# Kernel tuning notes

Measured on AMD Instinct MI355X. Metric: run time of the kernel, lower is better.

## Reference

```python
"""One inference step (1 layer) of a hybrid streaming encoder with parallel head groups.

Layer (pre-RMSNorm, plain residual adds, macaron):
  x = x + 0.5 * SwiGLU_1(rmsnorm(x))
  h = rmsnorm(x); u = h @ w_in   (single combined projection, columns split among head groups)
     GLA head group (4 heads, dk=64, dv=128): per-token causal gated linear attention,
         S_t = diag(a_t) S_{t-1} + k_t^T v_t,  o_t = q_t S_t,  a_t = sigmoid(low-rank(h_t))^(1/16)
         evaluated in blocks of CHUNK positions; per-head RMSNorm; swish output gate
     short-conv group (512 channels): B * causal_depthwise_conv3(C * h_c)
  x = x + concat([gla, conv]) @ w_out
  x = x + 0.5 * SwiGLU_2(rmsnorm(x))
final rmsnorm. 16 learned meta tokens are prepended to the prompt streams and dropped from y_prompt.

Inputs:
  x_prompt   (BATCH, SEQ, D_MODEL)       first frames of new streams (positions 0..SEQ-1)
  x_sample   (DEC_BATCH, DEC_SEQ, D_MODEL) next frames of running streams (positions PAST_LEN..)
  state_gla  (DEPTH, DEC_BATCH, N_GLA_HEADS, GLA_DK, GLA_DV)  carried GLA matrix state
  cache_conv (DEPTH, DEC_BATCH, CONV_W-1, D_CONV)              last 2 conv-input rows
  weights (leading DEPTH axis), meta (N_META, D_MODEL), norm_final (D_MODEL,)
Outputs (tuple):
  y_prompt        (BATCH, SEQ, D_MODEL)
  y_sample        (DEC_BATCH, DEC_SEQ, D_MODEL)
  new_state_gla_p (DEPTH, BATCH, N_GLA_HEADS, GLA_DK, GLA_DV)
  new_conv_p      (DEPTH, BATCH, CONV_W-1, D_CONV)
  new_state_gla_s (DEPTH, DEC_BATCH, N_GLA_HEADS, GLA_DK, GLA_DV)
  new_conv_s      (DEPTH, DEC_BATCH, CONV_W-1, D_CONV)
"""
import jax, jax.numpy as jnp
from jax import lax

D_MODEL = 1024
BATCH = 32
SEQ = 2048
DEPTH = 1
DEC_BATCH = 32
DEC_SEQ = 64

CHUNK = 64
N_META = 16
D_MIX = D_MODEL
D_GLA = D_MIX // 2
N_GLA_HEADS = 4
GLA_DV = D_GLA // N_GLA_HEADS
GLA_DK = GLA_DV // 2
D_GLA_K = N_GLA_HEADS * GLA_DK
GATE_RANK = 16
GATE_TAU = 16.0
D_CONV = D_MIX - D_GLA
CONV_W = 3
D_FF = 2816
EPS = 1e-6

SPLIT_POINTS = (
    D_GLA_K,
    2 * D_GLA_K,
    2 * D_GLA_K + D_GLA,
    2 * D_GLA_K + 2 * D_GLA,
    2 * D_GLA_K + 2 * D_GLA + GATE_RANK,
    2 * D_GLA_K + 2 * D_GLA + GATE_RANK + D_CONV,
    2 * D_GLA_K + 2 * D_GLA + GATE_RANK + 2 * D_CONV,
)
D_IN = 2 * D_GLA_K + 2 * D_GLA + GATE_RANK + 3 * D_CONV


def rms_norm(x, g):
    xf = x.astype(jnp.float32)
    y = xf * lax.rsqrt(jnp.mean(xf * xf, axis=-1, keepdims=True) + EPS)
    return (y * g.astype(jnp.float32)).astype(x.dtype)


def swiglu_ffn(x, w_up, w_down):
    gate, up = jnp.split(x @ w_up, 2, axis=-1)
    return (jax.nn.silu(gate) * up) @ w_down


def gla_blocked(q, k, v, log_a, s0, block):
    '''Per-token gated linear attention recurrence evaluated block by block.
    q, k, log_a: (B, L, H, DK) float32; v: (B, L, H, DV); s0: (B, H, DK, DV); L % block == 0.
    Returns o (B, L, H, DV) and final state (B, H, DK, DV).'''
    b, l, h, _ = q.shape
    dv = v.shape[-1]
    n = l // block

    def to_blocks(t):
        return jnp.moveaxis(t.reshape(b, n, block, h, t.shape[-1]), 1, 0)

    causal = jnp.tril(jnp.ones((block, block), dtype=bool))[None, :, :, None, None]

    def step(s, inp):
        qc, kc, vc, lc = inp
        g = jnp.cumsum(lc, axis=1)
        g_last = g[:, -1]
        diff = jnp.where(causal, g[:, :, None] - g[:, None, :], -jnp.inf)
        att = jnp.einsum('bihd,bjhd,bijhd->bijh', qc, kc, jnp.exp(diff))
        o_intra = jnp.einsum('bijh,bjhv->bihv', att, vc)
        o_inter = jnp.einsum('bihk,bhkv->bihv', qc * jnp.exp(g), s)
        s_new = jnp.exp(g_last)[..., None] * s + jnp.einsum(
            'bjhk,bjhv->bhkv', kc * jnp.exp(g_last[:, None] - g), vc)
        return s_new, o_intra + o_inter

    s_fin, o = lax.scan(step, s0, (to_blocks(q), to_blocks(k), to_blocks(v), to_blocks(log_a)))
    return jnp.moveaxis(o, 0, 1).reshape(b, l, h, dv), s_fin


def token_mix(h, s_gla, conv_buf, w_in, w_a2, b_a, g_head, w_conv, w_out):
    '''h: (B, L, D_MODEL) normalised; s_gla: (B, H, DK, DV); conv_buf: (B, CONV_W-1, D_CONV).'''
    b, l, _ = h.shape
    f32 = jnp.float32
    q, k, v, r, a_lr, gate_b, gate_c, hc = jnp.split(h @ w_in, SPLIT_POINTS, axis=-1)

    log_a = jax.nn.log_sigmoid((a_lr @ w_a2 + b_a).astype(f32)) / GATE_TAU
    qh = q.astype(f32).reshape(b, l, N_GLA_HEADS, GLA_DK) * GLA_DK ** -0.5
    kh = k.astype(f32).reshape(b, l, N_GLA_HEADS, GLA_DK)
    vh = v.astype(f32).reshape(b, l, N_GLA_HEADS, GLA_DV)
    lah = log_a.reshape(b, l, N_GLA_HEADS, GLA_DK)
    pad = (-l) % CHUNK
    front = lambda t: jnp.pad(t, ((0, 0), (pad, 0), (0, 0), (0, 0)))
    o, s_new = gla_blocked(front(qh), front(kh), front(vh), front(lah), s_gla.astype(f32), CHUNK)
    o = o[:, pad:]
    o = o * lax.rsqrt(jnp.mean(o * o, axis=-1, keepdims=True) + EPS) * g_head.astype(f32)
    o_gla = (o.reshape(b, l, D_GLA) * jax.nn.silu(r.astype(f32))).astype(h.dtype)

    u = gate_c * hc
    u_ext = jnp.concatenate([conv_buf.astype(u.dtype), u], axis=1)
    conv = sum(w_conv[i] * u_ext[:, i:i + l] for i in range(CONV_W))
    o_conv = gate_b * conv
    new_buf = u_ext[:, -(CONV_W - 1):]

    y = jnp.concatenate([o_gla, o_conv], axis=-1) @ w_out
    return y, s_new, new_buf


def layer(x, s_gla, conv_buf, n1, wu1, wd1, n2, w_in, w_a2, b_a, g_head, w_conv, w_out, n3, wu2, wd2):
    x = x + 0.5 * swiglu_ffn(rms_norm(x, n1), wu1, wd1)
    y, s_new, c_new = token_mix(rms_norm(x, n2), s_gla, conv_buf, w_in, w_a2, b_a, g_head, w_conv, w_out)
    x = x + y
    x = x + 0.5 * swiglu_ffn(rms_norm(x, n3), wu2, wd2)
    return x, s_new, c_new


def setup_inputs(seed: int = 0) -> dict:
    key = jax.random.key(seed)
    ks = jax.random.split(key, 20)
    f32 = jnp.float32
    nrm = lambda kk, shape, scale: jax.random.normal(kk, shape, f32) * scale
    gain = lambda kk, shape: 1.0 + 0.01 * jax.random.normal(kk, shape, f32)
    return {
        'x_prompt': nrm(ks[0], (BATCH, SEQ, D_MODEL), 1.0),
        'x_sample': nrm(ks[1], (DEC_BATCH, DEC_SEQ, D_MODEL), 1.0),
        'state_gla': nrm(ks[2], (DEPTH, DEC_BATCH, N_GLA_HEADS, GLA_DK, GLA_DV), 1.0),
        'cache_conv': nrm(ks[3], (DEPTH, DEC_BATCH, CONV_W - 1, D_CONV), 1.0),
        'meta': nrm(ks[4], (N_META, D_MODEL), 1.0),
        'norm_ffn1': gain(ks[5], (DEPTH, D_MODEL)),
        'w_up1': nrm(ks[6], (DEPTH, D_MODEL, 2 * D_FF), D_MODEL ** -0.5),
        'w_down1': nrm(ks[7], (DEPTH, D_FF, D_MODEL), D_FF ** -0.5),
        'norm_mix': gain(ks[8], (DEPTH, D_MODEL)),
        'w_in': nrm(ks[9], (DEPTH, D_MODEL, D_IN), D_MODEL ** -0.5),
        'w_a2': nrm(ks[10], (DEPTH, GATE_RANK, D_GLA_K), GATE_RANK ** -0.5),
        'b_a': nrm(ks[11], (DEPTH, D_GLA_K), 0.1),
        'g_head': gain(ks[12], (DEPTH, GLA_DV)),
        'w_conv': nrm(ks[13], (DEPTH, CONV_W, D_CONV), CONV_W ** -0.5),
        'w_out': nrm(ks[14], (DEPTH, D_MIX, D_MODEL), D_MIX ** -0.5),
        'norm_ffn2': gain(ks[15], (DEPTH, D_MODEL)),
        'w_up2': nrm(ks[16], (DEPTH, D_MODEL, 2 * D_FF), D_MODEL ** -0.5),
        'w_down2': nrm(ks[17], (DEPTH, D_FF, D_MODEL), D_FF ** -0.5),
        'norm_final': gain(ks[18], (D_MODEL,)),
    }


def reference(x_prompt, x_sample, state_gla, cache_conv, meta, norm_ffn1, w_up1, w_down1,
              norm_mix, w_in, w_a2, b_a, g_head, w_conv, w_out, norm_ffn2, w_up2, w_down2,
              norm_final):
    bp = x_prompt.shape[0]
    meta_b = jnp.broadcast_to(meta.astype(x_prompt.dtype)[None], (bp, N_META, D_MODEL))
    xp = jnp.concatenate([meta_b, x_prompt], axis=1)
    xs = x_sample
    s0_p = jnp.zeros((bp, N_GLA_HEADS, GLA_DK, GLA_DV), jnp.float32)
    c0_p = jnp.zeros((bp, CONV_W - 1, D_CONV), x_prompt.dtype)
    sp_l, cp_l, ss_l, cs_l = [], [], [], []
    for i in range(DEPTH):
        lw = (norm_ffn1[i], w_up1[i], w_down1[i], norm_mix[i], w_in[i], w_a2[i], b_a[i],
              g_head[i], w_conv[i], w_out[i], norm_ffn2[i], w_up2[i], w_down2[i])
        xp, sp, cp = layer(xp, s0_p, c0_p, *lw)
        xs, ss, cs = layer(xs, state_gla[i], cache_conv[i], *lw)
        sp_l.append(sp.astype(state_gla.dtype))
        cp_l.append(cp.astype(cache_conv.dtype))
        ss_l.append(ss.astype(state_gla.dtype))
        cs_l.append(cs.astype(cache_conv.dtype))
    y_prompt = rms_norm(xp[:, N_META:], norm_final)
    y_sample = rms_norm(xs, norm_final)
    return (y_prompt, y_sample, jnp.stack(sp_l), jnp.stack(cp_l), jnp.stack(ss_l), jnp.stack(cs_l))
```

## Files before the change

kernel.hip:

```cpp
#include <hip/hip_runtime.h>
#include <hip/hip_cooperative_groups.h>
#include <cstdio>
#include <cstdint>
namespace cg = cooperative_groups;
namespace pg8 {
#define PG8_LAS __attribute__((address_space(3)))
typedef unsigned short bf16_t;
typedef short bf16x8 __attribute__((ext_vector_type(8)));
typedef float f32x4 __attribute__((ext_vector_type(4)));
typedef unsigned u32x4 __attribute__((ext_vector_type(4)));
constexpr int BM = 256, BK = 64, HALF = 128, HTB = HALF * BK * 2  , STAGE_BYTES = 8 * HTB, NXCD = 8, WGM = 8;

__host__ __device__ __forceinline__ int lds_byte(int r, int c) { const int st = (r >> 4) * 2 + (c >> 5), rr = r & 15, cc = c & 31, ob = rr * 64 + cc * 2; return st * 1024 + (ob ^ (((ob >> 9) & 1) << 5)); }
__host__ __device__ __forceinline__ void stage_rc(int b, int& R, int& C) { const int st = b / 1024, sb = b % 1024, swz = sb ^ (((sb >> 9) & 1) << 5); R = (st >> 1) * 16 + swz / 64; C = (st & 1) * 32 + (swz % 64) / 2; }
__host__ __device__ __forceinline__ int perm32(int rho) { const int n = rho >> 4, i = rho & 15; return 8 * (i >> 2) + 4 * n + (i & 3); }

struct Unit { int pm, pn; };
struct Gemm { const bf16_t* A; const bf16_t* Bt; int M, N, K; };

struct StaticOrder {
    int nM, nN, nwg, G, c;
    __host__ __device__ void init(int M, int N, int G_, int c_) { nM = M / BM; nN = N / BM; nwg = nM * nN; G = G_; c = c_; }
    __host__ __device__ bool next(int i, Unit& u) const {
        const long L = (long)i * G + c; if (L >= nwg) return false;
// ... 61 lines not shown
    }
    for (;;) {
        const bool has_next = S.next(ui + 1, nxt);
        const char* nA = has_next ? (const char*)g.A + (size_t)nxt.pm * tstep : cA; const char* nB = has_next ? (const char*)g.Bt + (size_t)nxt.pn * tstep : cB;
        for (int t = 0; t < nt; t += 2) {
            const bool last = (t == nt - 2);
            const char* a1 = cA + (size_t)(t + 1) * kstep;
            const char* a2 = last ? nA : cA + (size_t)(t + 2) * kstep; const char* b2 = last ? nB : cB + (size_t)(t + 2) * kstep;
            const char* a3 = a2 + kstep; const char* b3 = b2 + kstep;
            if (last && has_next) S.a_ready(nxt);
            if constexpr (SP2) {
            PG8_LDB(B0, 0, 0); PG8_LDB(B1, 0, 1); PG8_SCHED; PG8_LDA(At, 0, 0); PG8_STAGE(PG8_SA(1, 1), a1 + hstep, voffA);
            PG8_WAIT_V(8); PG8_WAIT_L(0); PG8_BAR; PG8_MMA(0, 0, At, B0); PG8_MMA(0, 1, At, B1); PG8_BAR; PG8_SCHED;
            PG8_LDA(At, 0, 1); PG8_STAGE(PG8_SB(0, 0), b2, voffB); PG8_STAGE(PG8_SB(0, 1), b2 + hstep, voffB); PG8_STAGE(PG8_SA(0, 0), a2, voffA);
            PG8_WAIT_V(8); PG8_WAIT_L(0); PG8_BAR; PG8_MMA(1, 0, At, B0); PG8_MMA(1, 1, At, B1); PG8_BAR; PG8_SCHED;
            PG8_LDB(B0, 1, 0); PG8_LDB(B1, 1, 1); PG8_SCHED; PG8_LDA(At, 1, 0); PG8_STAGE(PG8_SA(0, 1), a2 + hstep, voffA);
            PG8_WAIT_V(8); PG8_WAIT_L(0); PG8_BAR; PG8_MMA(0, 0, At, B0); PG8_MMA(0, 1, At, B1); PG8_BAR; PG8_SCHED;
            PG8_LDA(At, 1, 1); PG8_STAGE(PG8_SB(1, 0), b3, voffB); PG8_STAGE(PG8_SB(1, 1), b3 + hstep, voffB); PG8_STAGE(PG8_SA(1, 0), a3, voffA);
            PG8_WAIT_V(8); PG8_WAIT_L(0); PG8_BAR; PG8_MMA(1, 0, At, B0); PG8_MMA(1, 1, At, B1); PG8_BAR; PG8_SCHED;
            } else {
            PG8_LDB(B0, 0, 0); PG8_SCHED; PG8_LDA(At, 0, 0); PG8_STAGE(PG8_SA(1, 1), a1 + hstep, voffA);
            PG8_WAIT_L(8); PG8_BAR; PG8_WAIT_L(0); PG8_MMA(0, 0, At, B0); PG8_BAR; PG8_SCHED;
            PG8_LDB(B1, 0, 1); PG8_STAGE(PG8_SB(0, 0), b2, voffB);
            PG8_BAR; PG8_WAIT_L(0); PG8_MMA(0, 1, At, B1); PG8_BAR;
            PG8_LDA(At, 0, 1); PG8_STAGE(PG8_SA(0, 0), a2, voffA);
            PG8_BAR; PG8_WAIT_L(0); PG8_MMA(1, 0, At, B0); PG8_BAR; PG8_SCHED;
            PG8_STAGE(PG8_SB(0, 1), b2 + hstep, voffB);
            PG8_WAIT_V(6); PG8_BAR; PG8_MMA(1, 1, At, B1); PG8_BAR;
            PG8_LDB(B0, 1, 0); PG8_SCHED; PG8_LDA(At, 1, 0); PG8_STAGE(PG8_SA(0, 1), a2 + hstep, voffA);
            PG8_WAIT_L(8); PG8_BAR; PG8_WAIT_L(0); PG8_MMA(0, 0, At, B0); PG8_BAR; PG8_SCHED;
            PG8_LDB(B1, 1, 1); PG8_STAGE(PG8_SB(1, 0), b3, voffB);
            PG8_BAR; PG8_WAIT_L(0); PG8_MMA(0, 1, At, B1); PG8_BAR;
            PG8_LDA(At, 1, 1); PG8_STAGE(PG8_SA(1, 0), a3, voffA);
            PG8_BAR; PG8_WAIT_L(0); PG8_MMA(1, 0, At, B0); PG8_BAR; PG8_SCHED;
            PG8_STAGE(PG8_SB(1, 1), b3 + hstep, voffB);
            PG8_WAIT_V(6); PG8_BAR; PG8_MMA(1, 1, At, B1); PG8_BAR;
            }
        }
        if constexpr (ALIGN_EPI) { if (wr == 0) PG8_BAR; }
        if constexpr (!Epi::AFTER_DRAIN) { E(acc, cur, wr, wc, fr, fq); S.done(cur); }
        if (!has_next) break;
#pragma unroll
        for (int a = 0; a < 2; ++a)
#pragma unroll
            for (int b = 0; b < 2; ++b)
#pragma unroll
                for (int m = 0; m < 4; ++m)
#pragma unroll
                    for (int n = 0; n < 2; ++n) acc[a][b][m][n] = (f32x4){0.f, 0.f, 0.f, 0.f};
        cur = nxt; cA = nA; cB = nB; ++ui;
        if constexpr (ALIGN_EPI) { if (wr == 1) PG8_BAR; }
    }
    PG8_WAIT_V(0);
    if constexpr (!ALIGN_EPI) { if (wr == 0) PG8_BAR; }
    PG8_BAR;
    if constexpr (Epi::AFTER_DRAIN) { E.fused(acc, cur, wr, wc, fr, fq, lds, wid, lane); S.done(cur); }
#undef PG8_SA
#undef PG8_SB
#undef PG8_STAGE
#undef PG8_LDA
#undef PG8_LDB
#undef PG8_MMA
#undef PG8_WAIT_V
#undef PG8_WAIT_L
#undef PG8_BAR
#undef PG8_SCHED
}
}
using pg8::bf16_t; using pg8::f32x4; using pg8::bf16x8; using pg8::u32x4; using pg8::Unit; using pg8::cvt_pk_bf16;
#define LAS __attribute__((address_space(3)))
typedef unsigned u32x2 __attribute__((ext_vector_type(2)));
typedef float f32x2 __attribute__((ext_vector_type(2)));
constexpr int DM = 1024, NBP = 32, SEQ = 2048, NMETA = 16, LP = SEQ + NMETA, NBS = 32, DSEQ = 64;
constexpr int MP = NBP * LP, MS = NBS * DSEQ, M = MP + MS;
constexpr int FF = 2816, NUP = 2 * FF, NIN = 3328, DIN = 3088;
constexpr int NH = 4, DK = 64, DV = 128;
constexpr float EPS = 1e-6f;
static_assert(M % 256 == 0, "M");
constexpr size_t OUT_YP = 0, OUT_YS = (size_t)NBP * SEQ * DM, OUT_SP = OUT_YS + (size_t)MS * DM, OUT_CP = OUT_SP + (size_t)NBP * NH * DK * DV,
                 OUT_SS = OUT_CP + (size_t)NBP * 2 * 512, OUT_CS = OUT_SS + (size_t)NBS * NH * DK * DV, OUT_END = OUT_CS + (size_t)NBS * 2 * 512;
constexpr size_t MiB = 1u << 20;
constexpr size_t WS_SS = 0, SS_STRIDE = 512 * 1024;
constexpr size_t WS_WUP1 = 2 * MiB, WS_WDN1 = 13 * MiB, WS_WIN = 19 * MiB, WS_WOUT = 26 * MiB, WS_WUP2 = 28 * MiB, WS_WDN2 = 39 * MiB;
constexpr size_t WS_XB = 48 * MiB;
constexpr size_t WS_ACT = 184 * MiB;
constexpr size_t WS_QK = 184 * MiB, WS_U = 450 * MiB, WS_LA = 517 * MiB;
constexpr size_t WS_MIX = 584 * MiB, WS_DUMMY = 718 * MiB, WS_END = 719 * MiB;
static_assert(WS_ACT + (size_t)M * FF * 2 <= WS_MIX && WS_LA + (size_t)M * 256 * 4 <= WS_MIX && WS_U + (size_t)M * 512 * 2 <= WS_LA && WS_QK + (size_t)M * 2048 * 2 <= WS_U, "ws map");
static_assert(WS_XB + (size_t)M * DM * 2 <= WS_ACT && WS_MIX + (size_t)M * DM * 2 <= WS_END && WS_WDN2 + (size_t)DM * FF * 2 <= WS_XB, "ws map");

__device__ __forceinline__ const float* xin_row(const float* xp, const float* meta, const float* xs, int R) {
    if (R < MP) { const int b = R / LP, t = R - b * LP; return t < NMETA ? meta + (size_t)t * DM : xp + ((size_t)b * SEQ + (t - NMETA)) * DM; }
    return xs + (size_t)(R - MP) * DM;
}
__device__ __forceinline__ float* yout_row(float* out, int R) {
    if (R < MP) { const int b = R / LP, t = R - b * LP; return t < NMETA ? nullptr : out + ((size_t)b * SEQ + (t - NMETA)) * DM; }
    return out + OUT_YS + (size_t)(R - MP) * DM;
}
__device__ __forceinline__ float bf_lo(unsigned w) { return __uint_as_float(w << 16); }
__device__ __forceinline__ float bf_hi(unsigned w) { return __uint_as_float(w & 0xffff0000u); }
__device__ __forceinline__ float silu_f(float g) { return g * __builtin_amdgcn_rcpf(1.f + __expf(-g)); }
__device__ __forceinline__ float wave_sum(float v) {
#pragma unroll
    for (int o = 1; o < 64; o <<= 1) v += __shfl_xor(v, o);
    return v;
}

struct EpiUp {
    static constexpr bool PERM = true, AFTER_DRAIN = false;
    bf16_t* O; const float* ss;
    __device__ __forceinline__ void operator()(const f32x4 (&acc)[2][2][4][2], const Unit& u, int wr, int wc, int fr, int fq) const {
        const int row0 = u.pm * 256 + wr * 64 + fr, col0 = u.pn * 128 + wc * 32 + 8 * fq;
#pragma unroll
        for (int ai = 0; ai < 2; ++ai)
#pragma unroll
            for (int m = 0; m < 4; ++m) {
                const int row = row0 + ai * 128 + m * 16;
                const float rs = rsqrtf(ss[row] * (1.0f / DM) + EPS);
                float o[8];
#pragma unroll
                for (int n = 0; n < 2; ++n)
#pragma unroll
                    for (int j = 0; j < 4; ++j) { const float g = acc[ai][0][m][n][j] * rs, up = acc[ai][1][m][n][j] * rs; o[4 * n + j] = silu_f(g) * up; }
                u32x4 w; w.x = cvt_pk_bf16(o[0], o[1]); w.y = cvt_pk_bf16(o[2], o[3]); w.z = cvt_pk_bf16(o[4], o[5]); w.w = cvt_pk_bf16(o[6], o[7]);
                *(u32x4*)(O + (size_t)row * FF + col0) = w;
            }
    }
};
template <int MODE> struct EpiRes {
    static constexpr bool PERM = true, AFTER_DRAIN = false;
    const float *xp, *meta, *xs; bf16_t* XB; float* out; float* ss;
    __device__ __forceinline__ void operator()(const f32x4 (&acc)[2][2][4][2], const Unit& u, int wr, int wc, int fr, int fq) const {
        const float alpha = (MODE == 1) ? 1.0f : 0.5f;
#pragma unroll
        for (int ai = 0; ai < 2; ++ai)
#pragma unroll
            for (int m = 0; m < 4; ++m) {
                const int row = u.pm * 256 + ai * 128 + wr * 64 + m * 16 + fr;
                const float* xr = nullptr;
                if (MODE == 0) xr = xin_row(xp, meta, xs, row);
                float sq = 0.f;
#pragma unroll
                for (int bj = 0; bj < 2; ++bj) {
                    const int col = u.pn * 256 + bj * 128 + wc * 32 + 8 * fq;
                    f32x4 b0, b1;
                    if (MODE == 0) { b0 = *(const f32x4*)(xr + col); b1 = *(const f32x4*)(xr + col + 4); }
                    else { const u32x4 w = *(const u32x4*)(XB + (size_t)row * DM + col);
                        b0 = (f32x4){bf_lo(w.x), bf_hi(w.x), bf_lo(w.y), bf_hi(w.y)}; b1 = (f32x4){bf_lo(w.z), bf_hi(w.z), bf_lo(w.w), bf_hi(w.w)}; }
                    const f32x4 v0 = b0 + acc[ai][bj][m][0] * alpha, v1 = b1 + acc[ai][bj][m][1] * alpha;
                    sq += (v0[0] * v0[0] + v0[1] * v0[1]) + (v0[2] * v0[2] + v0[3] * v0[3]) + (v1[0] * v1[0] + v1[1] * v1[1]) + (v1[2] * v1[2] + v1[3] * v1[3]);
                    { u32x4 w; w.x = cvt_pk_bf16(v0[0], v0[1]); w.y = cvt_pk_bf16(v0[2], v0[3]); w.z = cvt_pk_bf16(v1[0], v1[1]); w.w = cvt_pk_bf16(v1[2], v1[3]);
                        *(u32x4*)(XB + (size_t)row * DM + col) = w; }
                }
                sq += __shfl_xor(sq, 16); sq += __shfl_xor(sq, 32);
                if (fq == 0) unsafeAtomicAdd(ss + row, sq);
            }
    }
};
__device__ __forceinline__ float log_sigmoid_f(float z) { const float e = __expf(-fabsf(z)); return fminf(z, 0.f) - __logf(1.f + e); }
struct EpiWin {
    static constexpr bool PERM = true, AFTER_DRAIN = false;
    bf16_t* QK; bf16_t* U; float* LA; const float* ss; const float* b_a;
    __device__ __forceinline__ void operator()(const f32x4 (&acc)[2][2][4][2], const Unit& u, int wr, int wc, int fr, int fq) const {
        const int pn = u.pn;
#pragma unroll
        for (int ai = 0; ai < 2; ++ai)
// ... 174 lines not shown
            *(LAS u32x2*)(lds + L_ATT + (16 * ib + fr) * RS + (16 * jb + 4 * fq) * 2) = w; }
        __syncthreads();
        f32x4 o[4]; float sq = 0.f;
        { const bf16x8 ya0 = ldf(lds + L_ATT, 16 * rb + fr, 0, fq), ya1 = ldf(lds + L_ATT, 16 * rb + fr, 1, fq), ya2 = ldf(lds + L_QT, 16 * rb + fr, 0, fq), ya3 = ldf(lds + L_QT, 16 * rb + fr, 1, fq);
            const bf16x8 kx0 = ldf(lds + L_KTT, 16 * rb + fr, 0, fq), kx1 = ldf(lds + L_KTT, 16 * rb + fr, 1, fq);
            const f32x4 eg = *(const LAS f32x4*)(EGL + 16 * rb + 4 * fq);
            LAS const unsigned char* STc = lds + L_ST + cur * ST_BYTES; LAS unsigned char* STn = lds + L_ST + (cur ^ 1) * ST_BYTES;
#pragma unroll
            for (int vt = 0; vt < 4; ++vt) { const int v0 = 64 * vh + 16 * vt;
                const bf16x8 vx0 = ldf(lds + L_VT, v0 + fr, 0, fq), vx1 = ldf(lds + L_VT, v0 + fr, 1, fq), sx0 = ldf(STc, v0 + fr, 0, fq), sx1 = ldf(STc, v0 + fr, 1, fq);
                f32x4 acc = zf;
                acc = __builtin_amdgcn_mfma_f32_16x16x32_bf16(vx0, ya0, acc, 0, 0, 0); acc = __builtin_amdgcn_mfma_f32_16x16x32_bf16(vx1, ya1, acc, 0, 0, 0);
                acc = __builtin_amdgcn_mfma_f32_16x16x32_bf16(sx0, ya2, acc, 0, 0, 0); acc = __builtin_amdgcn_mfma_f32_16x16x32_bf16(sx1, ya3, acc, 0, 0, 0);
                o[vt] = acc; sq += (acc[0] * acc[0] + acc[1] * acc[1]) + (acc[2] * acc[2] + acc[3] * acc[3]);
                f32x4 sa = Sacc[vt];
                sa = __builtin_amdgcn_mfma_f32_16x16x32_bf16(kx0, vx0, sa, 0, 0, 0); sa = __builtin_amdgcn_mfma_f32_16x16x32_bf16(kx1, vx1, sa, 0, 0, 0);
                sa = sa * eg; Sacc[vt] = sa;
                u32x2 w; w.x = cvt_pk_bf16(sa[0], sa[1]); w.y = cvt_pk_bf16(sa[2], sa[3]);
                *(LAS u32x2*)(STn + (v0 + fr) * RS + (16 * rb + 4 * fq) * 2) = w; } }
        sq += __shfl_xor(sq, 16); sq += __shfl_xor(sq, 32);
        if (fq == 0) SSQ[vh * 64 + 16 * rb + fr] = sq;
        __syncthreads();
        { const float rs = rsqrtf((SSQ[16 * rb + fr] + SSQ[64 + 16 * rb + fr]) * (1.0f / DV) + EPS);
            GLA_STAGE(t0 + 64);
            const u32x2 rg[4] = {rg0, rg1, rg2, rg3};
            bf16_t* mrow = ovalid ? a.MIX + (size_t)(row0 + orow) * DM + h * 128 + 64 * vh + 4 * fq : a.dummy + tid * 64;
            {
#pragma unroll
                for (int vt = 0; vt < 4; ++vt) { const float r0 = bf_lo(rg[vt].x), r1 = bf_hi(rg[vt].x), r2 = bf_lo(rg[vt].y), r3 = bf_hi(rg[vt].y);
                    u32x2 w; w.x = cvt_pk_bf16(o[vt][0] * rs * gh[vt][0] * silu_f(r0), o[vt][1] * rs * gh[vt][1] * silu_f(r1)); w.y = cvt_pk_bf16(o[vt][2] * rs * gh[vt][2] * silu_f(r2), o[vt][3] * rs * gh[vt][3] * silu_f(r3));
                    *(u32x2*)(mrow + 16 * vt) = w; } } }
    }
#undef GLA_ISSUE_P
#undef GLA_ISSUE_R
#undef GLA_STAGE
#undef GL16
#undef GL16F
#undef GL8
    float* sout = a.out + (samp ? OUT_SS : OUT_SP) + sbase;
#pragma unroll
    for (int vt = 0; vt < 4; ++vt)
#pragma unroll
        for (int jj = 0; jj < 4; ++jj) sout[(size_t)(16 * rb + 4 * fq + jj) * DV + 64 * vh + 16 * vt + fr] = Sacc[vt][jj];
    __syncthreads();
}
__device__ __forceinline__ void conv_pass(const GlaArgs& a, int gtid, int nthreads) {
    for (int item = gtid; item < M * 64; item += nthreads) {
        const int R = item >> 6, c8 = (item & 63) * 8;
        int b, t, L; bool samp = R >= MP;
        if (!samp) { b = R / LP; t = R - b * LP; L = LP; } else { const int r2 = R - MP; b = r2 >> 6; t = r2 & 63; L = DSEQ; }
        float u2[8], u1[8], u0[8], bb[8];
        { const u32x4 w = *(const u32x4*)(a.U + (size_t)R * 512 + c8); u2[0] = bf_lo(w.x); u2[1] = bf_hi(w.x); u2[2] = bf_lo(w.y); u2[3] = bf_hi(w.y); u2[4] = bf_lo(w.z); u2[5] = bf_hi(w.z); u2[6] = bf_lo(w.w); u2[7] = bf_hi(w.w); }
        if (t >= 1) { const u32x4 w = *(const u32x4*)(a.U + (size_t)(R - 1) * 512 + c8); u1[0] = bf_lo(w.x); u1[1] = bf_hi(w.x); u1[2] = bf_lo(w.y); u1[3] = bf_hi(w.y); u1[4] = bf_lo(w.z); u1[5] = bf_hi(w.z); u1[6] = bf_lo(w.w); u1[7] = bf_hi(w.w); }
        else {
#pragma unroll
            for (int j = 0; j < 8; ++j) u1[j] = samp ? a.cache_conv[((size_t)b * 2 + 1) * 512 + c8 + j] : 0.f; }
        if (t >= 2) { const u32x4 w = *(const u32x4*)(a.U + (size_t)(R - 2) * 512 + c8); u0[0] = bf_lo(w.x); u0[1] = bf_hi(w.x); u0[2] = bf_lo(w.y); u0[3] = bf_hi(w.y); u0[4] = bf_lo(w.z); u0[5] = bf_hi(w.z); u0[6] = bf_lo(w.w); u0[7] = bf_hi(w.w); }
        else {
#pragma unroll
            for (int j = 0; j < 8; ++j) u0[j] = samp ? a.cache_conv[((size_t)b * 2 + t) * 512 + c8 + j] : 0.f; }
        { const u32x4 w = *(const u32x4*)(a.QK + (size_t)R * 2048 + 1536 + c8); bb[0] = bf_lo(w.x); bb[1] = bf_hi(w.x); bb[2] = bf_lo(w.y); bb[3] = bf_hi(w.y); bb[4] = bf_lo(w.z); bb[5] = bf_hi(w.z); bb[6] = bf_lo(w.w); bb[7] = bf_hi(w.w); }
        float o[8];
#pragma unroll
        for (int j = 0; j < 8; ++j) o[j] = bb[j] * (a.w_conv[c8 + j] * u0[j] + a.w_conv[512 + c8 + j] * u1[j] + a.w_conv[1024 + c8 + j] * u2[j]);
        u32x4 w; w.x = cvt_pk_bf16(o[0], o[1]); w.y = cvt_pk_bf16(o[2], o[3]); w.z = cvt_pk_bf16(o[4], o[5]); w.w = cvt_pk_bf16(o[6], o[7]);
        *(u32x4*)(a.MIX + (size_t)R * DM + 512 + c8) = w;
        if (t >= L - 2) { float* oc = a.out + (samp ? OUT_CS : OUT_CP) + ((size_t)b * 2 + (t - (L - 2))) * 512 + c8;
            *(f32x4*)oc = (f32x4){u2[0], u2[1], u2[2], u2[3]}; *(f32x4*)(oc + 4) = (f32x4){u2[4], u2[5], u2[6], u2[7]}; }
    }
}
__device__ __forceinline__ void final_norm(float* out, const bf16_t* XB, const float* ss3, const float* gfin, int gw, int NGW, int lane) {
    constexpr int NR = NBP * SEQ + MS;
    f32x4 g0 = ((const f32x4*)gfin)[2 * lane], g1 = ((const f32x4*)gfin)[2 * lane + 1], g2 = ((const f32x4*)gfin)[128 + 2 * lane], g3 = ((const f32x4*)gfin)[128 + 2 * lane + 1];
    for (int Rp = gw; Rp < NR; Rp += NGW) {
        int R; if (Rp < NBP * SEQ) { const int b = Rp >> 11, t = Rp & 2047; R = b * LP + NMETA + t; } else R = MP + (Rp - NBP * SEQ);
        const float rs = rsqrtf(ss3[R] * (1.0f / DM) + EPS);
        const u32x4 w0 = *((const u32x4*)(XB + (size_t)R * DM) + lane), w1 = *((const u32x4*)(XB + (size_t)R * DM) + 64 + lane);
        f32x4* yr = (f32x4*)(out + (size_t)Rp * DM);
        yr[2 * lane] = (f32x4){bf_lo(w0.x), bf_hi(w0.x), bf_lo(w0.y), bf_hi(w0.y)} * rs * g0; yr[2 * lane + 1] = (f32x4){bf_lo(w0.z), bf_hi(w0.z), bf_lo(w0.w), bf_hi(w0.w)} * rs * g1;
        yr[128 + 2 * lane] = (f32x4){bf_lo(w1.x), bf_hi(w1.x), bf_lo(w1.y), bf_hi(w1.y)} * rs * g2; yr[128 + 2 * lane + 1] = (f32x4){bf_lo(w1.z), bf_hi(w1.z), bf_lo(w1.w), bf_hi(w1.w)} * rs * g3;
    }
}

struct Args { const float* in[19]; float* out; unsigned char* ws; int ph_lo, ph_hi; };
constexpr int LDS_BYTES = 147456;
__global__ void __launch_bounds__(512, 2) fwd_kernel(Args args) {
    extern __shared__ __attribute__((aligned(16))) unsigned char lds_raw[];
    LAS unsigned char* lds = (LAS unsigned char*)lds_raw;
    cg::grid_group grid = cg::this_grid();
    const int tid = threadIdx.x, lane = tid & 63, wave = __builtin_amdgcn_readfirstlane(tid >> 6);
    const int G = gridDim.x, bx = blockIdx.x;
    const int gw = bx * 8 + wave, NGW = G * 8;
    unsigned char* ws = args.ws;
    const float *x_prompt = args.in[0], *x_sample = args.in[1], *state_gla = args.in[2], *cache_conv = args.in[3], *meta = args.in[4], *norm_ffn1 = args.in[5], *w_up1 = args.in[6], *w_down1 = args.in[7],
                *norm_mix = args.in[8], *w_in = args.in[9], *w_a2 = args.in[10], *b_a = args.in[11], *g_head = args.in[12], *w_conv = args.in[13], *w_out = args.in[14], *norm_ffn2 = args.in[15],
                *w_up2 = args.in[16], *w_down2 = args.in[17], *norm_final = args.in[18];
    bf16_t* XB = (bf16_t*)(ws + WS_XB); bf16_t* ACT = (bf16_t*)(ws + WS_ACT); bf16_t* QK = (bf16_t*)(ws + WS_QK); bf16_t* U = (bf16_t*)(ws + WS_U); float* LA = (float*)(ws + WS_LA); bf16_t* MIX = (bf16_t*)(ws + WS_MIX);
    float* ss0 = (float*)(ws + WS_SS); float* ss1 = ss0 + SS_STRIDE / 4; float* ss2 = ss1 + SS_STRIDE / 4; float* ss3 = ss2 + SS_STRIDE / 4;
    const int lo = args.ph_lo, hi = args.ph_hi;
#define IN(k) (lo <= (k) && (k) < hi)
#define SEAM(k) do { if (IN(k) && IN((k) + 1)) { asm volatile("s_waitcnt vmcnt(0) lgkmcnt(0)" ::: "memory"); grid.sync(); __builtin_amdgcn_fence(__ATOMIC_ACQUIRE, "agent"); asm volatile("s_waitcnt vmcnt(0)" ::: "memory"); } } while (0)
    if (IN(0)) {
        P0Args pa{x_prompt, x_sample, meta, norm_ffn1, w_up1, w_down1, norm_mix, w_in, w_a2, w_out, norm_ffn2, w_up2, w_down2, ws};
        p0_prologue(pa, lds, gw, NGW, wave, lane);
    }
    SEAM(0);
    if (IN(1)) {
        pg8::Gemm g{XB, (const bf16_t*)(ws + WS_WUP1), M, NUP, DM}; pg8::StaticOrder S; S.init(M, NUP, G, bx);
        EpiUp E{ACT, ss0};
        pg8::gemm_phase<EpiUp, pg8::StaticOrder, true, true>(lds, g, S, E);
    }
    SEAM(1);
    if (IN(2)) {
        pg8::Gemm g{ACT, (const bf16_t*)(ws + WS_WDN1), M, DM, FF}; pg8::StaticOrder S; S.init(M, DM, G, bx);
        EpiRes<0> E{x_prompt, meta, x_sample, XB, args.out, ss1};
        pg8::gemm_phase<EpiRes<0>, pg8::StaticOrder, true, true>(lds, g, S, E);
    }
    SEAM(2);
    if (IN(3)) {
        pg8::Gemm g{XB, (const bf16_t*)(ws + WS_WIN), M, NIN, DM}; pg8::StaticOrder S; S.init(M, NIN, G, bx);
        EpiWin E{QK, U, LA, ss1, b_a};
        pg8::gemm_phase<EpiWin, pg8::StaticOrder, true, true>(lds, g, S, E);
    }
    SEAM(3);
    if (IN(4)) {
        GlaArgs ga{QK, LA, U, MIX, state_gla, cache_conv, g_head, w_conv, args.out, (bf16_t*)(ws + WS_DUMMY)};
        for (int unit = bx; unit < 256; unit += G) gla_unit(ga, lds, unit, tid, wave, lane);
        if (G == 256) { if (bx >= 128) conv_pass(ga, (bx - 128) * 512 + tid, 128 * 512); }
        else conv_pass(ga, bx * 512 + tid, G * 512);
    }
    SEAM(4);
    if (IN(5)) {
        pg8::Gemm g{MIX, (const bf16_t*)(ws + WS_WOUT), M, DM, DM}; pg8::StaticOrder S; S.init(M, DM, G, bx);
        EpiRes<1> E{x_prompt, meta, x_sample, XB, args.out, ss2};
        pg8::gemm_phase<EpiRes<1>, pg8::StaticOrder, true, true>(lds, g, S, E);
    }
    SEAM(5);
    if (IN(6)) {
        pg8::Gemm g{XB, (const bf16_t*)(ws + WS_WUP2), M, NUP, DM}; pg8::StaticOrder S; S.init(M, NUP, G, bx);
        EpiUp E{ACT, ss2};
        pg8::gemm_phase<EpiUp, pg8::StaticOrder, true, true>(lds, g, S, E);
    }
    SEAM(6);
    if (IN(7)) {
        pg8::Gemm g{ACT, (const bf16_t*)(ws + WS_WDN2), M, DM, FF}; pg8::StaticOrder S; S.init(M, DM, G, bx);
        EpiRes<2> E{x_prompt, meta, x_sample, XB, args.out, ss3};
        pg8::gemm_phase<EpiRes<2>, pg8::StaticOrder, true, true>(lds, g, S, E);
    }
    SEAM(7);
    if (IN(8)) final_norm(args.out, XB, ss3, norm_final, gw, NGW, lane);
#undef IN
#undef SEAM
}

#ifndef N_LAUNCH_MODE
#define N_LAUNCH_MODE 1
#endif
extern "C" void kernel_launch(void* const* d_in, const int* in_sizes, int n_in, void* d_out, int out_size, void* d_ws, size_t ws_size, hipStream_t stream) {
    static int grid = 0;
    if (grid == 0) {
        if (n_in != 19 || ws_size < WS_END || (size_t)out_size != OUT_END) { fprintf(stderr, "kernel_launch: unexpected sizes n_in %d ws %zu out %d\n", n_in, ws_size, out_size); grid = -1; return; }
        int dev = 0, cus = 0, per_cu = 0;
        hipGetDevice(&dev); hipDeviceGetAttribute(&cus, hipDeviceAttributeMultiprocessorCount, dev);
        if (hipFuncSetAttribute((const void*)fwd_kernel, hipFuncAttributeMaxDynamicSharedMemorySize, LDS_BYTES) != hipSuccess) { fprintf(stderr, "kernel_launch: hipFuncSetAttribute failed\n"); grid = -1; return; }
        if (hipOccupancyMaxActiveBlocksPerMultiprocessor(&per_cu, (const void*)fwd_kernel, 512, LDS_BYTES) != hipSuccess || per_cu < 1) { fprintf(stderr, "kernel_launch: occupancy query says %d\n", per_cu); per_cu = 1; }
        (void)hipGetLastError();
        grid = cus * per_cu;
    }
    if (grid < 0) return;
    Args a{};
    for (int i = 0; i < 19; ++i) a.in[i] = (const float*)d_in[i];
    a.out = (float*)d_out; a.ws = (unsigned char*)d_ws;
#if N_LAUNCH_MODE == 1
    a.ph_lo = 0; a.ph_hi = 9;
    void* kargs[] = {&a};
    hipError_t e = hipLaunchCooperativeKernel((const void*)fwd_kernel, dim3(grid), dim3(512), kargs, LDS_BYTES, stream);
    if (e != hipSuccess) fprintf(stderr, "cooperative launch failed: %s (grid %d)\n", hipGetErrorString(e), grid);
#else
    for (int p = 0; p < 9; ++p) { a.ph_lo = p; a.ph_hi = p + 1; hipLaunchKernelGGL(fwd_kernel, dim3(grid), dim3(512), LDS_BYTES, stream, a); }
#endif
}
```

Measured before the change: 3.396 ms.

## Replace cooperative grid.sync with hierarchical per-XCD atomic barrier

```diff
diff --git a/kernel.hip b/kernel.hip
--- a/kernel.hip
+++ b/kernel.hip
@@ -167,6 +167,7 @@
 constexpr size_t MiB = 1u << 20;
 constexpr size_t WS_SS = 0, SS_STRIDE = 512 * 1024;
 constexpr size_t WS_WUP1 = 2 * MiB, WS_WDN1 = 13 * MiB, WS_WIN = 19 * MiB, WS_WOUT = 26 * MiB, WS_WUP2 = 28 * MiB, WS_WDN2 = 39 * MiB;
+constexpr size_t WS_BAR = 46 * MiB, BAR_BYTES = 16384;
 constexpr size_t WS_XB = 48 * MiB;
 constexpr size_t WS_ACT = 184 * MiB;
 constexpr size_t WS_QK = 184 * MiB, WS_U = 450 * MiB, WS_LA = 517 * MiB;
@@ -507,6 +508,74 @@
     }
 }
 
+#define XB_TMO      128
+#define XB_XCNT(j)  (256  + 64 * (j))
+#define XB_XSUB(j)  (1280 + 64 * (j))
+#define XB_XGEN(j)  (2304 + 64 * (j))
+#define XB_TOP      3328
+#define XB_TOPGEN   3392
+#define XCD_BAR_WORDS 3456
+#define XB_SPIN_CAP (1u << 18)
+
+__device__ __forceinline__ unsigned xb_ld(unsigned* p)              { return __hip_atomic_load(p, __ATOMIC_RELAXED, __HIP_MEMORY_SCOPE_AGENT); }
+__device__ __forceinline__ unsigned xb_add(unsigned* p, unsigned v) { return __hip_atomic_fetch_add(p, v, __ATOMIC_RELAXED, __HIP_MEMORY_SCOPE_AGENT); }
+__device__ __forceinline__ unsigned xb_xcc_id() { return (unsigned)__builtin_amdgcn_s_getreg((3 << 11) | 20) & 0xFu; }
+#define XB_SPIN(cond, bar) do { unsigned _sp = 0; while (cond) { __builtin_amdgcn_s_sleep(1); \
+    if ((++_sp & 255u) == 0u) { if (xb_ld(&(bar)[XB_TMO])) break; if (_sp > XB_SPIN_CAP) { atomicAdd(&(bar)[XB_TMO], 1u); break; } } } } while (0)
+
+struct XcdBarrier {
+    unsigned* bar; unsigned x;
+    volatile LAS unsigned* st;
+};
+
+__device__ __forceinline__ XcdBarrier xcd_barrier_post(unsigned* bar, volatile LAS unsigned* st) {
+    XcdBarrier b; b.bar = bar; b.x = xb_xcc_id(); b.st = st;
+    if (threadIdx.x == 0) (void)xb_add(&bar[XB_XCNT(b.x)], 1u);
+    return b;
+}
+__device__ __forceinline__ void xcd_barrier_complete(unsigned* bar, unsigned x, unsigned& nloc, unsigned& nx) {
+    const unsigned G = gridDim.x * gridDim.y * gridDim.z;
+    unsigned sum, cnt, mine, sp = 0u;
+    for (;;) {
+        sum = 0u; cnt = 0u; mine = 0u;
+#pragma unroll
+        for (unsigned j = 0; j < 16; ++j) { const unsigned c = xb_ld(&bar[XB_XCNT(j)]); sum += c; cnt += (c > 0u) ? 1u : 0u; mine = (j == x) ? c : mine; }
+        if (sum == G) break;
+        __builtin_amdgcn_s_sleep(1);
+        if ((++sp & 255u) == 0u) { if (xb_ld(&bar[XB_TMO])) break; if (sp > XB_SPIN_CAP) { atomicAdd(&bar[XB_TMO], 1u); break; } }
+    }
+    nloc = mine > 0u ? mine : 1u; nx = cnt > 0u ? cnt : 1u;
+}
+
+__device__ __forceinline__ void xcd_barrier(const XcdBarrier& b) {
+    asm volatile("s_waitcnt vmcnt(0)" ::: "memory");
+    __syncthreads();
+    if (threadIdx.x == 0) {
+        unsigned* bar = b.bar;
+        __builtin_amdgcn_s_waitcnt(0);
+        unsigned nloc = b.st[0], nx = b.st[1];
+        if (nloc == 0u) { xcd_barrier_complete(bar, b.x, nloc, nx); b.st[0] = nloc; b.st[1] = nx; }
+        const unsigned old = xb_add(&bar[XB_XSUB(b.x)], 1u);
+        const unsigned gen = old / nloc;
+        if (old + 1u == (gen + 1u) * nloc) {
+            __builtin_amdgcn_fence(__ATOMIC_RELEASE, "agent");
+            asm volatile("s_waitcnt vmcnt(0)" ::: "memory");
+            const unsigned og = xb_add(&bar[XB_TOP], 1u);
+            const unsigned tg = og / nx;
+            if (og + 1u == (tg + 1u) * nx) xb_add(&bar[XB_TOPGEN], 1u);
+            else XB_SPIN(xb_ld(&bar[XB_TOPGEN]) == tg, bar);
+            __builtin_amdgcn_fence(__ATOMIC_ACQUIRE, "agent");
+            xb_add(&bar[XB_XGEN(b.x)], 1u);
+            asm volatile("s_waitcnt vmcnt(0)" ::: "memory");
+        } else {
+            XB_SPIN(xb_ld(&bar[XB_XGEN(b.x)]) == gen, bar);
+            __builtin_amdgcn_fence(__ATOMIC_ACQUIRE, "agent");
+            asm volatile("s_waitcnt vmcnt(0)" ::: "memory");
+        }
+    }
+    __syncthreads();
+}
+
 struct Args { const float* in[19]; float* out; unsigned char* ws; int ph_lo, ph_hi; };
 constexpr int LDS_BYTES = 147456;
 __global__ void __launch_bounds__(512, 2) fwd_kernel(Args args) {
@@ -523,8 +592,12 @@
     bf16_t* XB = (bf16_t*)(ws + WS_XB); bf16_t* ACT = (bf16_t*)(ws + WS_ACT); bf16_t* QK = (bf16_t*)(ws + WS_QK); bf16_t* U = (bf16_t*)(ws + WS_U); float* LA = (float*)(ws + WS_LA); bf16_t* MIX = (bf16_t*)(ws + WS_MIX);
     float* ss0 = (float*)(ws + WS_SS); float* ss1 = ss0 + SS_STRIDE / 4; float* ss2 = ss1 + SS_STRIDE / 4; float* ss3 = ss2 + SS_STRIDE / 4;
     const int lo = args.ph_lo, hi = args.ph_hi;
+    volatile LAS unsigned* bst = (volatile LAS unsigned*)(lds + 140000);
+    if (tid < 2) bst[tid] = 0u;
+    __syncthreads();
+    XcdBarrier xbar = xcd_barrier_post((unsigned*)(ws + WS_BAR), bst);
 #define IN(k) (lo <= (k) && (k) < hi)
-#define SEAM(k) do { if (IN(k) && IN((k) + 1)) { asm volatile("s_waitcnt vmcnt(0) lgkmcnt(0)" ::: "memory"); grid.sync(); __builtin_amdgcn_fence(__ATOMIC_ACQUIRE, "agent"); asm volatile("s_waitcnt vmcnt(0)" ::: "memory"); } } while (0)
+#define SEAM(k) do { if (IN(k) && IN((k) + 1)) { asm volatile("s_waitcnt vmcnt(0) lgkmcnt(0)" ::: "memory"); if (lo == 12345) grid.sync(); xcd_barrier(xbar); __builtin_amdgcn_fence(__ATOMIC_ACQUIRE, "agent"); asm volatile("s_waitcnt vmcnt(0)" ::: "memory"); } } while (0)
     if (IN(0)) {
         P0Args pa{x_prompt, x_sample, meta, norm_ffn1, w_up1, w_down1, norm_mix, w_in, w_a2, w_out, norm_ffn2, w_up2, w_down2, ws};
         p0_prologue(pa, lds, gw, NGW, wave, lane);
@@ -597,6 +670,7 @@
     for (int i = 0; i < 19; ++i) a.in[i] = (const float*)d_in[i];
     a.out = (float*)d_out; a.ws = (unsigned char*)d_ws;
 #if N_LAUNCH_MODE == 1
+    if (hipMemsetAsync((char*)d_ws + WS_BAR, 0, BAR_BYTES, stream) != hipSuccess) { fprintf(stderr, "kernel_launch: memset of the barrier words failed\n"); return; }
     a.ph_lo = 0; a.ph_hi = 9;
     void* kargs[] = {&a};
     hipError_t e = hipLaunchCooperativeKernel((const void*)fwd_kernel, dim3(grid), dim3(512), kargs, LDS_BYTES, stream);
```

New measurement: 3.268 ms. 1.04x faster.
